# Performance work log

Hardware: AMD Instinct MI355X
Metric: run time of the kernel (lower is better)

The kernel has to match this reference:

```python
"""Hybrid parallel-branch backbone for a flow-matching generator over latent tokens.

Runs DEPTH layers of one trunk. Each layer is a single adaLN-modulated mixer sub-layer.
Three softmax token mixers run in parallel on the same normalised input:
  A: grouped-query attention with per-head QK RMS-norm and 2-D axial rotary positions,
  B: multi-head latent attention (low-rank compressed KV, decoupled 2-D rotary key),
  C: differential attention (difference of two softmax maps, learned lambda, per-head subln).
Each branch output is multiplied by its own SiLU gate path, projected to D_MODEL,
merged by per-channel sigmoid gates, and passed through one output projection.
Context tokens are an un-noised prefix that shares all layer weights, is modulated by
c_ctx, and reads only context keys; latent queries read all context keys plus all
latent keys in one softmax.

Inputs:  x (BATCH, SEQ, D_MODEL), c (BATCH, D_MODEL), ctx (BATCH, CTX_LEN, D_MODEL),
         c_ctx (D_MODEL,), per-layer parameters stacked on a leading DEPTH axis.
Output:  latent stream (BATCH, SEQ, D_MODEL).
"""
import math
import jax
import jax.numpy as jnp
from jax import lax
import numpy as np

D_MODEL = 2048
BATCH = 4
SEQ = 4096
DEPTH = 4

GRID_W = 64
CTX_LEN = 256
Q_BLOCK = 128
ROPE_THETA = 10000.0
EPS = 1e-6

HEAD_DIM = 128
BRANCH_WIDTH = 1024
N_BRANCHES = 3
GQA_HEADS = 8
GQA_KV_HEADS = 2
GQA_GROUP = GQA_HEADS // GQA_KV_HEADS
MLA_HEADS = 8
MLA_NOPE = 128
MLA_ROPE = 64
MLA_V = 128
MLA_KV_RANK = 512
DIFF_HEADS = 8
DIFF_QK = 64
DIFF_V = 128

IN_SIZES = (
    GQA_HEADS * HEAD_DIM,
    GQA_KV_HEADS * HEAD_DIM,
    GQA_KV_HEADS * HEAD_DIM,
    MLA_HEADS * (MLA_NOPE + MLA_ROPE),
    MLA_KV_RANK,
    MLA_ROPE,
    DIFF_HEADS * 2 * DIFF_QK,
    DIFF_HEADS * 2 * DIFF_QK,
    DIFF_HEADS * DIFF_V,
    N_BRANCHES * BRANCH_WIDTH,
    N_BRANCHES * D_MODEL,
)
IN_COLS = sum(IN_SIZES)


def rms_norm(x, w):
    x32 = x.astype(jnp.float32)
    y = x32 * lax.rsqrt(jnp.mean(jnp.square(x32), axis=-1, keepdims=True) + EPS)
    return (y * w.astype(jnp.float32)).astype(x.dtype)


def axial_rope_tables(pos_row, pos_col, rot_dim):
    axis_dim = rot_dim // 2
    inv_freq = ROPE_THETA ** (-jnp.arange(0, axis_dim, 2, dtype=jnp.float32) / axis_dim)
    ang_r = pos_row[:, None] * inv_freq
    ang_c = pos_col[:, None] * inv_freq
    ang = jnp.concatenate([ang_r, ang_r, ang_c, ang_c], axis=-1)
    return jnp.cos(ang), jnp.sin(ang)


def rotate_half(x):
    x1, x2 = jnp.split(x, 2, axis=-1)
    return jnp.concatenate([-x2, x1], axis=-1)


def apply_axial_rope(x, tab):
    cos, sin = tab
    shape = (cos.shape[0],) + (1,) * (x.ndim - 3) + (cos.shape[1],)
    cos = cos.reshape(shape).astype(x.dtype)
    sin = sin.reshape(shape).astype(x.dtype)
    xr, xc = jnp.split(x, 2, axis=-1)
    rot = jnp.concatenate([rotate_half(xr), rotate_half(xc)], axis=-1)
    return x * cos + rot * sin


def attn_probs(q, k):
    s = jnp.einsum('bqhgd,bkhd->bhgqk', q.astype(jnp.float32), k.astype(jnp.float32))
    return jax.nn.softmax(s * (q.shape[-1] ** -0.5), axis=-1)


def attn_apply(p, v):
    return jnp.einsum('bhgqk,bkhd->bqhgd', p.astype(v.dtype), v)


def sweep_query_blocks(fn, qs):
    b, n = qs[0].shape[:2]
    nblk = n // Q_BLOCK
    to_blocks = lambda a: jnp.moveaxis(a.reshape((b, nblk, Q_BLOCK) + a.shape[2:]), 1, 0)
    from_blocks = lambda a: jnp.moveaxis(a, 0, 1).reshape((b, n) + a.shape[3:])
    out = lax.map(fn, tuple(to_blocks(q) for q in qs))
    return jax.tree_util.tree_map(from_blocks, out)


def stream_qkv(h, p, tabs):
    b, n, _ = h.shape
    splits = [int(i) for i in np.cumsum(IN_SIZES)[:-1]]
    (gq, gk, gv, mq, mckv, mkr, dq, dk, dv, gate_in, merge_in) = jnp.split(h @ p['w_in'], splits, axis=-1)
    gq = rms_norm(gq.reshape(b, n, GQA_KV_HEADS, GQA_GROUP, HEAD_DIM), p['gqa_q_norm'])
    gk = rms_norm(gk.reshape(b, n, GQA_KV_HEADS, HEAD_DIM), p['gqa_k_norm'])
    gv = gv.reshape(b, n, GQA_KV_HEADS, HEAD_DIM)
    mq = mq.reshape(b, n, MLA_HEADS, 1, MLA_NOPE + MLA_ROPE)
    mq_nope = rms_norm(mq[..., :MLA_NOPE], p['mla_q_nope_norm'])
    mq_rope = rms_norm(mq[..., MLA_NOPE:], p['mla_q_rope_norm'])
    c_kv = rms_norm(mckv, p['mla_kv_norm'])
    mk_nope = rms_norm((c_kv @ p['mla_w_uk']).reshape(b, n, MLA_HEADS, MLA_NOPE), p['mla_k_nope_norm'])
    mv = (c_kv @ p['mla_w_uv']).reshape(b, n, MLA_HEADS, MLA_V)
    mk_rope = rms_norm(mkr, p['mla_k_rope_norm'])[:, :, None, :]
    dq = rms_norm(dq.reshape(b, n, DIFF_HEADS, 2, DIFF_QK), p['diff_q_norm'])
    dk = rms_norm(dk.reshape(b, n, DIFF_HEADS, 2, DIFF_QK), p['diff_k_norm'])
    dv = dv.reshape(b, n, DIFF_HEADS, DIFF_V)
    if tabs is not None:
        gq = apply_axial_rope(gq, tabs[HEAD_DIM])
        gk = apply_axial_rope(gk, tabs[HEAD_DIM])
        mq_rope = apply_axial_rope(mq_rope, tabs[MLA_ROPE])
        mk_rope = apply_axial_rope(mk_rope, tabs[MLA_ROPE])
        dq = apply_axial_rope(dq, tabs[DIFF_QK])
        dk = apply_axial_rope(dk, tabs[DIFF_QK])
    mq = jnp.concatenate([mq_nope, mq_rope], axis=-1)
    mk = jnp.concatenate([mk_nope, jnp.broadcast_to(mk_rope, (b, n, MLA_HEADS, MLA_ROPE))], axis=-1)
    queries = (gq, mq, dq[:, :, :, 0:1, :], dq[:, :, :, 1:2, :])
    kv = (gk, gv, mk, mv, dk[:, :, :, 0, :], dk[:, :, :, 1, :], dv)
    return queries, kv, gate_in, merge_in


def attend_all(queries, kv, lam):
    gq, mq, dq1, dq2 = queries
    gk, gv, mk, mv, dk1, dk2, dv = kv
    o_a = attn_apply(attn_probs(gq, gk), gv)
    o_b = attn_apply(attn_probs(mq, mk), mv)
    o_c = attn_apply(attn_probs(dq1, dk1) - lam * attn_probs(dq2, dk2), dv)
    return o_a, o_b, o_c


def merge_branches(outs, gate_in, merge_in, p, lam_init):
    o_a, o_b, o_c = outs
    b, n = gate_in.shape[:2]
    o_c = rms_norm(o_c.reshape(b, n, DIFF_HEADS, DIFF_V), p['diff_subln']) * (1.0 - lam_init)
    branches = (o_a.reshape(b, n, BRANCH_WIDTH), o_b.reshape(b, n, BRANCH_WIDTH), o_c.reshape(b, n, BRANCH_WIDTH))
    g = jnp.split(jax.nn.silu(gate_in), N_BRANCHES, axis=-1)
    m = jnp.split(jax.nn.sigmoid(merge_in + p['b_merge']), N_BRANCHES, axis=-1)
    y = (m[0] * ((branches[0] * g[0]) @ p['w_br_gqa'])
         + m[1] * ((branches[1] * g[1]) @ p['w_br_mla'])
         + m[2] * ((branches[2] * g[2]) @ p['w_br_diff']))
    return y @ p['w_out']


def setup_inputs(seed: int = 0) -> dict:
    key = jax.random.key(seed)
    ks = jax.random.split(key, 32)
    counter = iter(range(32))

    def nrm(shape, scale):
        return jax.random.normal(ks[next(counter)], shape, jnp.float32) * scale

    def gain(dim):
        return 1.0 + nrm((DEPTH, dim), 0.02)

    L = DEPTH
    return {
        'x': nrm((BATCH, SEQ, D_MODEL), 1.0),
        'c': nrm((BATCH, D_MODEL), 1.0),
        'ctx': nrm((BATCH, CTX_LEN, D_MODEL), 1.0),
        'c_ctx': nrm((D_MODEL,), 1.0),
        'norm_w': gain(D_MODEL),
        'w_ada': nrm((L, D_MODEL, 3 * D_MODEL), 0.5 * D_MODEL ** -0.5),
        'b_ada': nrm((L, 3 * D_MODEL), 0.01),
        'w_in': nrm((L, D_MODEL, IN_COLS), D_MODEL ** -0.5),
        'b_merge': nrm((L, N_BRANCHES * D_MODEL), 0.01),
        'gqa_q_norm': gain(HEAD_DIM),
        'gqa_k_norm': gain(HEAD_DIM),
        'mla_q_nope_norm': gain(MLA_NOPE),
        'mla_q_rope_norm': gain(MLA_ROPE),
        'mla_kv_norm': gain(MLA_KV_RANK),
        'mla_w_uk': nrm((L, MLA_KV_RANK, MLA_HEADS * MLA_NOPE), MLA_KV_RANK ** -0.5),
        'mla_w_uv': nrm((L, MLA_KV_RANK, MLA_HEADS * MLA_V), MLA_KV_RANK ** -0.5),
        'mla_k_nope_norm': gain(MLA_NOPE),
        'mla_k_rope_norm': gain(MLA_ROPE),
        'diff_q_norm': gain(DIFF_QK),
        'diff_k_norm': gain(DIFF_QK),
        'diff_lambda_q1': nrm((L, DIFF_QK), 0.1),
        'diff_lambda_k1': nrm((L, DIFF_QK), 0.1),
        'diff_lambda_q2': nrm((L, DIFF_QK), 0.1),
        'diff_lambda_k2': nrm((L, DIFF_QK), 0.1),
        'diff_subln': gain(DIFF_V),
        'w_br_gqa': nrm((L, BRANCH_WIDTH, D_MODEL), BRANCH_WIDTH ** -0.5),
        'w_br_mla': nrm((L, BRANCH_WIDTH, D_MODEL), BRANCH_WIDTH ** -0.5),
        'w_br_diff': nrm((L, BRANCH_WIDTH, D_MODEL), BRANCH_WIDTH ** -0.5),
        'w_out': nrm((L, D_MODEL, D_MODEL), D_MODEL ** -0.5),
    }


def reference(x, c, ctx, c_ctx, norm_w, w_ada, b_ada, w_in, b_merge,
              gqa_q_norm, gqa_k_norm,
              mla_q_nope_norm, mla_q_rope_norm, mla_kv_norm, mla_w_uk, mla_w_uv,
              mla_k_nope_norm, mla_k_rope_norm,
              diff_q_norm, diff_k_norm, diff_lambda_q1, diff_lambda_k1,
              diff_lambda_q2, diff_lambda_k2, diff_subln,
              w_br_gqa, w_br_mla, w_br_diff, w_out):
    n = x.shape[1]
    rows = n // GRID_W
    pos_row = jnp.repeat(jnp.arange(rows, dtype=jnp.float32), GRID_W)
    pos_col = jnp.tile(jnp.arange(GRID_W, dtype=jnp.float32), rows)
    tabs = {d: axial_rope_tables(pos_row, pos_col, d) for d in (HEAD_DIM, MLA_ROPE, DIFF_QK)}

    silu_c = jax.nn.silu(c)
    silu_cc = jax.nn.silu(c_ctx)
    for l in range(DEPTH):
        p = dict(
            w_in=w_in[l], b_merge=b_merge[l],
            gqa_q_norm=gqa_q_norm[l], gqa_k_norm=gqa_k_norm[l],
            mla_q_nope_norm=mla_q_nope_norm[l], mla_q_rope_norm=mla_q_rope_norm[l],
            mla_kv_norm=mla_kv_norm[l], mla_w_uk=mla_w_uk[l], mla_w_uv=mla_w_uv[l],
            mla_k_nope_norm=mla_k_nope_norm[l], mla_k_rope_norm=mla_k_rope_norm[l],
            diff_q_norm=diff_q_norm[l], diff_k_norm=diff_k_norm[l], diff_subln=diff_subln[l],
            w_br_gqa=w_br_gqa[l], w_br_mla=w_br_mla[l], w_br_diff=w_br_diff[l], w_out=w_out[l],
        )
        shift, scale, gate = jnp.split(silu_c @ w_ada[l] + b_ada[l], 3, axis=-1)
        shift_c, scale_c, gate_c = jnp.split(silu_cc @ w_ada[l] + b_ada[l], 3, axis=-1)
        h_lat = rms_norm(x, norm_w[l]) * (1.0 + scale[:, None, :]) + shift[:, None, :]
        h_ctx = rms_norm(ctx, norm_w[l]) * (1.0 + scale_c) + shift_c

        q_lat, kv_lat, gate_lat, merge_lat = stream_qkv(h_lat, p, tabs)
        q_ctx, kv_ctx, gate_ctx, merge_ctx = stream_qkv(h_ctx, p, None)

        lam_init = 0.8 - 0.6 * math.exp(-0.3 * l)
        lam = (jnp.exp(jnp.sum(diff_lambda_q1[l].astype(jnp.float32) * diff_lambda_k1[l].astype(jnp.float32)))
               - jnp.exp(jnp.sum(diff_lambda_q2[l].astype(jnp.float32) * diff_lambda_k2[l].astype(jnp.float32)))
               + lam_init)

        kv_all = tuple(jnp.concatenate([kc, kl], axis=1) for kc, kl in zip(kv_ctx, kv_lat))
        o_lat = sweep_query_blocks(lambda qb: attend_all(qb, kv_all, lam), q_lat)
        out_lat = merge_branches(o_lat, gate_lat, merge_lat, p, lam_init)
        if l < DEPTH - 1:
            o_ctx = attend_all(q_ctx, kv_ctx, lam)
            out_ctx = merge_branches(o_ctx, gate_ctx, merge_ctx, p, lam_init)
            ctx = ctx + gate_c * out_ctx
        x = x + gate[:, None, :] * out_lat
    return x
```

## Files before the change

### kernel.hip

```cpp
#include <hip/hip_runtime.h>
#include <hip/hip_cooperative_groups.h>
#include <cstdio>
#include <cstdint>
namespace cg = cooperative_groups;

#ifndef MK_MASK
#define MK_MASK 127
#endif
#ifndef MK_ATYPE
#define MK_ATYPE 7
#endif
#ifndef MK_G1T
#define MK_G1T 127
#endif
#ifndef MK_COOP
#define MK_COOP 1
#endif

#define LAS __attribute__((address_space(3)))
typedef unsigned short bf16_t;
typedef short bf16x8 __attribute__((ext_vector_type(8)));
typedef short s16x4 __attribute__((ext_vector_type(4)));
typedef float f32x4 __attribute__((ext_vector_type(4)));
typedef float f32x16 __attribute__((ext_vector_type(16)));
typedef unsigned u32x4 __attribute__((ext_vector_type(4)));
typedef unsigned u32x2 __attribute__((ext_vector_type(2)));

constexpr int DM = 2048, NBATCH = 4, SEQ = 4096, CTXL = 256, DEPTH = 4;
constexpr int MLAT = NBATCH * SEQ, MCTX = NBATCH * CTXL, MTOT = MLAT + MCTX;
constexpr int INC = 15936, NIN = 16128;
constexpr float EPS = 1e-6f;
constexpr int NPH = 1 + 6 * DEPTH;

constexpr size_t alignup(size_t x) { return (x + 255) / 256 * 256; }
constexpr size_t WS_MOD = 0;
constexpr size_t WS_TC64 = WS_MOD + alignup((size_t)DEPTH * 5 * 6144 * 4);
constexpr size_t WS_TS64 = WS_TC64 + 4096, WS_TC128 = WS_TS64 + 4096, WS_TS128 = WS_TC128 + 8192;
constexpr size_t WS_LAM = WS_TS128 + 8192;
constexpr size_t WS_WIN = WS_LAM + 256;
constexpr size_t WS_WUP = WS_WIN + (size_t)DEPTH * NIN * DM * 2;
constexpr size_t WS_WBR = WS_WUP + (size_t)DEPTH * 2048 * 512 * 2;
constexpr size_t WS_WOUT = WS_WBR + (size_t)DEPTH * 2048 * 3072 * 2;
constexpr size_t WS_H = WS_WOUT + (size_t)DEPTH * 2048 * 2048 * 2;
constexpr size_t WS_QA = WS_H + (size_t)MTOT * 2048 * 2;
constexpr size_t WS_KA = WS_QA + (size_t)MTOT * 1024 * 2;
constexpr size_t WS_VA = WS_KA + (size_t)MTOT * 256 * 2;
constexpr size_t WS_QB = WS_VA + (size_t)MTOT * 256 * 2;
constexpr size_t WS_KB = WS_QB + (size_t)MTOT * 1536 * 2;
constexpr size_t WS_CKV = WS_KB + (size_t)MTOT * 1536 * 2;
constexpr size_t WS_VB = WS_CKV + (size_t)MTOT * 512 * 2;
constexpr size_t WS_QC = WS_VB + (size_t)MTOT * 1024 * 2;
constexpr size_t WS_KC = WS_QC + (size_t)MTOT * 1024 * 2;
constexpr size_t WS_VC = WS_KC + (size_t)MTOT * 1024 * 2;
constexpr size_t WS_GATE = WS_VC + (size_t)MTOT * 1024 * 2;
// ... 432 lines not shown
    unsigned b0 = cvt_pk_bf16(P[BASE + 4], P[BASE + 5]), b1 = cvt_pk_bf16(P[BASE + 6], P[BASE + 7]);                              \
    auto r0 = __builtin_amdgcn_permlane32_swap(a0, b0, false, false); auto r1 = __builtin_amdgcn_permlane32_swap(a1, b1, false, false); \
    u32x4 w = {r0[0], r1[0], r0[1], r1[1]}; OUT = *reinterpret_cast<bf16x8*>(&w); } while (0)
    PK4(p0, 0, pa0); PK4(p0, 8, pa1); PK4(p1, 0, pa2); PK4(p1, 8, pa3);
#undef PK4
}
template <int DQK>
__device__ __forceinline__ void qkt(f32x16& p0, f32x16& p1, const LAS char* Ks, const bf16x8 (&qr)[DQK / 16], int r32, int hi) {
    constexpr int RB = DQK * 2;
    p0 = f32x16{}; p1 = f32x16{};
#pragma unroll
    for (int d0 = 0; d0 < DQK / 16; ++d0) { const int cb = (d0 * 16 + hi * 8) * 2;
        const bf16x8 b0 = *(const LAS bf16x8*)(Ks + kswz<RB>(r32, cb));
        const bf16x8 b1 = *(const LAS bf16x8*)(Ks + kswz<RB>(32 + r32, cb));
        p0 = __builtin_amdgcn_mfma_f32_32x32x16_bf16(b0, qr[d0], p0, 0, 0, 0);
        p1 = __builtin_amdgcn_mfma_f32_32x32x16_bf16(b1, qr[d0], p1, 0, 0, 0); }
}
constexpr int V_BYTES = 64 * 128 * 2, K_OFF = 2 * V_BYTES, K_STRIDE = 64 * 192 * 2, LI_OFF = K_OFF + 2 * K_STRIDE;

template <int DQK, bool DOUBLE>
__device__ __forceinline__ void attn_pass(const bf16_t* __restrict__ Q, int ldq, const bf16_t* __restrict__ Kg, int ldk, const bf16_t* __restrict__ Vg, int ldv,
                                          int rowc, int rowl, int NT, float C, float nMB, f32x16 (&o)[4], float& l_reg, LAS char* lds, int tid) {
    constexpr int RB = DQK * 2, NCH = DQK / 8, NLD = NCH / 8;
    const int wid = tid >> 6, lane = tid & 63, r32 = lane & 31, hi = lane >> 5;
    LAS char* V_lds = lds; LAS char* K_lds = lds + K_OFF;
    bf16x8 qr[DQK / 16];
    { const bf16_t* Qw = Q + (size_t)(wid * 32 + r32) * ldq + hi * 8;
#pragma unroll
      for (int d0 = 0; d0 < DQK / 16; ++d0) qr[d0] = *(const bf16x8*)(Qw + d0 * 16); }
#pragma unroll
    for (int d = 0; d < 4; ++d) o[d] = f32x16{};
    l_reg = 0.f;
    const int sr = tid >> 4, sc = (tid & 15) * 8, vst0 = v_st(sr, sc), vst1 = v_st(32 + sr, sc);
    int krow[NLD], kcol[NLD], kst[NLD];
#pragma unroll
    for (int i = 0; i < NLD; ++i) { const int id = tid + 512 * i; krow[i] = id / NCH; kcol[i] = (id % NCH) * 8; kst[i] = kswz<RB>(krow[i], kcol[i] * 2); }
    const unsigned vb0 = (unsigned)(uintptr_t)V_lds + v_rd_base(lane);
    bf16x8 vs0, vs1, ks[NLD];
#define KROW0(j) ((j) < 4 ? rowc + 64 * (j) : rowl + 64 * ((j) - 4))
#define SLOAD(j) do { const size_t _r0 = (size_t)KROW0(j); vs0 = *(const bf16x8*)(Vg + (_r0 + sr) * ldv + sc); vs1 = *(const bf16x8*)(Vg + (_r0 + 32 + sr) * ldv + sc); \
    _Pragma("unroll") for (int _i = 0; _i < NLD; ++_i) ks[_i] = *(const bf16x8*)(Kg + (_r0 + krow[_i]) * ldk + kcol[_i]); } while (0)
#define SWRITE(b) do { *(LAS bf16x8*)(V_lds + (b) * V_BYTES + vst0) = vs0; *(LAS bf16x8*)(V_lds + (b) * V_BYTES + vst1) = vs1; \
    _Pragma("unroll") for (int _i = 0; _i < NLD; ++_i) *(LAS bf16x8*)(K_lds + (b) * K_STRIDE + kst[_i]) = ks[_i]; } while (0)
    bf16x8 pa0, pa1, pa2, pa3;
    __syncthreads();
    if constexpr (!DOUBLE) {
        f32x16 p0, p1;
        SLOAD(0); SWRITE(0); __syncthreads();
        for (int j = 0; j < NT; ++j) {
            const int b = j & 1;
            if (j + 1 < NT) SLOAD(j + 1);
            SBAR(); qkt<DQK>(p0, p1, K_lds + b * K_STRIDE, qr, r32, hi);
            partialSM(p0, p1, C, nMB); finishSM(p0, p1, l_reg, pa0, pa1, pa2, pa3); SBAR();
            pv_d0(o, vb0 + b * V_BYTES, pa0, pa1, pa2, pa3);
            if (j + 1 < NT) SWRITE(b ^ 1);
            __syncthreads();
        }
    } else {
    f32x16 pA0, pA1, pB0, pB1;
    SLOAD(0); SWRITE(0); __syncthreads();
    qkt<DQK>(pA0, pA1, K_lds, qr, r32, hi); partialSM(pA0, pA1, C, nMB);
    SLOAD(1); SWRITE(1); __syncthreads();
    for (int j = 1; j + 1 < NT; j += 2) {
        SBAR(); qkt<DQK>(pB0, pB1, K_lds + K_STRIDE, qr, r32, hi);
        finishSM(pA0, pA1, l_reg, pa0, pa1, pa2, pa3); SBAR();
        SLOAD(j + 1); SBAR();
        pv_d0(o, vb0, pa0, pa1, pa2, pa3); partialSM(pB0, pB1, C, nMB);
        __syncthreads(); SWRITE(0); __syncthreads();
        SBAR(); qkt<DQK>(pA0, pA1, K_lds, qr, r32, hi);
        finishSM(pB0, pB1, l_reg, pa0, pa1, pa2, pa3); SBAR();
        SLOAD(j + 2); SBAR();
        pv_d0(o, vb0 + V_BYTES, pa0, pa1, pa2, pa3); partialSM(pA0, pA1, C, nMB);
        __syncthreads(); SWRITE(1); __syncthreads();
    }
    SBAR(); qkt<DQK>(pB0, pB1, K_lds + K_STRIDE, qr, r32, hi);
    finishSM(pA0, pA1, l_reg, pa0, pa1, pa2, pa3); SBAR();
    pv_d0(o, vb0, pa0, pa1, pa2, pa3); partialSM(pB0, pB1, C, nMB);
    finishSM(pB0, pB1, l_reg, pa0, pa1, pa2, pa3); SBAR();
    pv_d0(o, vb0 + V_BYTES, pa0, pa1, pa2, pa3);
    }
#undef KROW0
#undef SLOAD
#undef SWRITE
}
__device__ __forceinline__ void row_recip(float l_reg, float (&rli)[16], LAS float* li, int r32, int hi) {
    if (hi == 0) li[r32] = l_reg;
    asm volatile("s_waitcnt lgkmcnt(0)" ::: "memory");
#pragma unroll
    for (int r = 0; r < 16; ++r) rli[r] = __builtin_amdgcn_rcpf(li[crow(r, hi)]);
    asm volatile("s_waitcnt lgkmcnt(0)" ::: "memory");
}
}

struct AttnBufs { const bf16_t *QA, *KA, *VA, *QB, *KB, *VB, *QC, *KC, *VC, *GATE; bf16_t* BR; float* SCR; const float* lamv; const float* subln; float lam_init; };

__device__ __forceinline__ void attn_item(const AttnBufs& T, int type, int b, int h, int qrow0, int NT, LAS char* lds, int tid_) {
    asm volatile("" : "+v"(tid_));
    const int tid = tid_, wid = tid >> 6, lane = tid & 63, r32 = lane & 31, hi = lane >> 5;
    const int rowc = MLAT + b * CTXL, rowl = b * SEQ;
    LAS float* li = (LAS float*)(lds + att::LI_OFF) + wid * 64;
    constexpr float LOG2E = 1.4426950408889634f;
    f32x16 o[4]; float l_reg; float rli[16];
    const size_t orow0 = (size_t)qrow0 + wid * 32;
    if (type == 0 && (MK_ATYPE & 1)) {
        att::attn_pass<128, true>(T.QA + (size_t)qrow0 * 1024 + h * 128, 1024, T.KA + (h >> 2) * 128, 256, T.VA + (h >> 2) * 128, 256, rowc, rowl, NT,
                            0.08838834764831845f * LOG2E, T.lamv[1], o, l_reg, lds, tid);
    } else if (type == 1 && (MK_ATYPE & 2)) {
        att::attn_pass<192, false>(T.QB + (size_t)qrow0 * 1536 + h * 192, 1536, T.KB + h * 192, 1536, T.VB + h * 128, 1024, rowc, rowl, NT,
                            0.07216878364870323f * LOG2E, T.lamv[2], o, l_reg, lds, tid);
    } else if (MK_ATYPE & 4) {
        att::attn_pass<64, true>(T.QC + (size_t)qrow0 * 1024 + h * 128, 1024, T.KC + h * 128, 1024, T.VC + h * 128, 1024, rowc, rowl, NT,
                           0.125f * LOG2E, T.lamv[3], o, l_reg, lds, tid);
        att::row_recip(l_reg, rli, li, r32, hi);
        f32x4* scr = (f32x4*)(T.SCR + ((size_t)blockIdx.x * 512 + tid) * 64);
#pragma unroll
        for (int d0 = 0; d0 < 4; ++d0)
#pragma unroll
            for (int q = 0; q < 4; ++q) scr[d0 * 4 + q] = (f32x4){o[d0][q * 4] * rli[q * 4], o[d0][q * 4 + 1] * rli[q * 4 + 1], o[d0][q * 4 + 2] * rli[q * 4 + 2], o[d0][q * 4 + 3] * rli[q * 4 + 3]};
        att::attn_pass<64, true>(T.QC + (size_t)qrow0 * 1024 + h * 128 + 64, 1024, T.KC + h * 128 + 64, 1024, T.VC + h * 128, 1024, rowc, rowl, NT,
                           0.125f * LOG2E, T.lamv[3], o, l_reg, lds, tid);
    }
    att::row_recip(l_reg, rli, li, r32, hi);
    if (type == 2) {
        const float lam = T.lamv[0];
        const f32x4* scr = (const f32x4*)(T.SCR + ((size_t)blockIdx.x * 512 + tid) * 64);
#pragma unroll
        for (int d0 = 0; d0 < 4; ++d0)
#pragma unroll
            for (int q = 0; q < 4; ++q) { const f32x4 a = scr[d0 * 4 + q];
#pragma unroll
                for (int j = 0; j < 4; ++j) o[d0][q * 4 + j] = a[j] - lam * (o[d0][q * 4 + j] * rli[q * 4 + j]); }
    } else {
#pragma unroll
        for (int d0 = 0; d0 < 4; ++d0)
#pragma unroll
            for (int r = 0; r < 16; ++r) o[d0][r] *= rli[r];
    }
    __syncthreads();
    LAS float* stg = (LAS float*)(lds + wid * 16896);
#pragma unroll
    for (int d0 = 0; d0 < 4; ++d0)
#pragma unroll
        for (int r = 0; r < 16; ++r) stg[att::crow(r, hi) * 132 + d0 * 32 + r32] = o[d0][r];
    asm volatile("s_waitcnt lgkmcnt(0)" ::: "memory");
    {
        const int rr = lane >> 5, c4 = (lane & 31) * 4;
        const int col = type * 1024 + h * 128 + c4;
        f32x4 wsub = {1.f, 1.f, 1.f, 1.f};
        if (type == 2) { wsub = *(const f32x4*)(T.subln + c4) * (1.f - T.lam_init); }
        const bf16_t* gp = T.GATE + (orow0 + rr) * 3072 + col; bf16_t* op = T.BR + (orow0 + rr) * 3072 + col;
#pragma unroll 4
        for (int i = 0; i < 16; ++i) {
            f32x4 v = *(const LAS f32x4*)(stg + (2 * i + rr) * 132 + c4);
            const u32x2 gg = *(const u32x2*)(gp + (size_t)i * 2 * 3072);
            if (type == 2) {
                float s = (v[0] * v[0] + v[1] * v[1]) + (v[2] * v[2] + v[3] * v[3]);
                s += __shfl_xor(s, 1); s += __shfl_xor(s, 2); s += __shfl_xor(s, 4); s += __shfl_xor(s, 8); s += __shfl_xor(s, 16);
                v = v * (rsqrtf(s * (1.f / 128.f) + EPS)) * wsub;
            }
            u32x2 w; w.x = cvt_pk_bf16(v[0] * bf2f(gg.x & 0xffffu), v[1] * bf2f(gg.x >> 16)); w.y = cvt_pk_bf16(v[2] * bf2f(gg.y & 0xffffu), v[3] * bf2f(gg.y >> 16));
            *(u32x2*)(op + (size_t)i * 2 * 3072) = w;
        }
    }
}

__device__ __forceinline__ void transpose_item(const float* __restrict__ W, int ldw, int k0, int srccol, const float* __restrict__ kscale,
                                               bf16_t* __restrict__ WT, int ldt, int n0, int kdst0, LAS float* scr, int lane) {
#pragma unroll 8
    for (int i = 0; i < 32; ++i) { const int kk = 2 * i + (lane >> 5);
        float v = srccol >= 0 ? W[(size_t)(k0 + kk) * ldw + srccol] : 0.f;
        if (kscale) v *= kscale[k0 + kk];
        scr[kk * 33 + (lane & 31)] = v; }
    asm volatile("s_waitcnt lgkmcnt(0)" ::: "memory");
    const int c = lane & 7;
#pragma unroll
    for (int j = 0; j < 4; ++j) { const int n = (lane >> 3) + 8 * j; const LAS float* s = scr + (8 * c) * 33 + n;
        u32x4 o; o.x = cvt_pk_bf16(s[0 * 33], s[1 * 33]); o.y = cvt_pk_bf16(s[2 * 33], s[3 * 33]); o.z = cvt_pk_bf16(s[4 * 33], s[5 * 33]); o.w = cvt_pk_bf16(s[6 * 33], s[7 * 33]);
// ... 2 lines not shown
}
__device__ const float INVF32[16] = {1.000000000e+00f, 5.623413324e-01f, 3.162277639e-01f, 1.778279394e-01f, 1.000000015e-01f, 5.623413250e-02f, 3.162277490e-02f, 1.778279431e-02f,
    9.999999776e-03f, 5.623413250e-03f, 3.162277630e-03f, 1.778279431e-03f, 1.000000047e-03f, 5.623413017e-04f, 3.162277571e-04f, 1.778279402e-04f};
__device__ const float INVF64[32] = {1.000000000e+00f, 7.498942614e-01f, 5.623413324e-01f, 4.216965139e-01f, 3.162277639e-01f, 2.371373773e-01f, 1.778279394e-01f, 1.333521307e-01f,
    1.000000015e-01f, 7.498941571e-02f, 5.623413250e-02f, 4.216965288e-02f, 3.162277490e-02f, 2.371373773e-02f, 1.778279431e-02f, 1.333521493e-02f, 9.999999776e-03f, 7.498941850e-03f,
    5.623413250e-03f, 4.216964822e-03f, 3.162277630e-03f, 2.371373586e-03f, 1.778279431e-03f, 1.333521446e-03f, 1.000000047e-03f, 7.498942432e-04f, 5.623413017e-04f, 4.216965172e-04f,
    3.162277571e-04f, 2.371373703e-04f, 1.778279402e-04f, 1.333521504e-04f};
__device__ __forceinline__ void sincos_d(double x, float& s, float& c) {
    const double twopi = 6.283185307179586476925;
    const double k = __builtin_rint(x / twopi), r = x - k * twopi, r2 = r * r;
    double st = r, ct = 1.0, ss = r, cs = 1.0;
    for (int n = 1; n <= 16; ++n) { ct *= -r2 / (double)((2 * n - 1) * (2 * n)); st *= -r2 / (double)((2 * n) * (2 * n + 1)); cs += ct; ss += st; }
    s = (float)ss; c = (float)cs;
}
__device__ __forceinline__ float absmax_n(const float* w, int n) { float m = 0.f; for (int i = 0; i < n; ++i) m = fmaxf(m, fabsf(w[i])); return m; }

struct Args { const float* in[29]; float* out; unsigned char* ws; int ph_lo, ph_hi, coop, pad; };

__global__ void __launch_bounds__(512, 2) mega_fwd(Args args) {
    extern __shared__ __attribute__((aligned(16))) unsigned char lds_raw[];
    LAS unsigned char* lds = (LAS unsigned char*)lds_raw;
    const int G = gridDim.x, bx = blockIdx.x;
    const int vcu = (G % 8 == 0) ? (bx % 8) * (G / 8) + bx / 8 : bx;
    unsigned char* ws = args.ws;
    float* MOD = (float*)(ws + WS_MOD);
    float* TC64 = (float*)(ws + WS_TC64); float* TS64 = (float*)(ws + WS_TS64); float* TC128 = (float*)(ws + WS_TC128); float* TS128 = (float*)(ws + WS_TS128);
    float* LAM = (float*)(ws + WS_LAM);
    bf16_t* WIN = (bf16_t*)(ws + WS_WIN); bf16_t* WUP = (bf16_t*)(ws + WS_WUP); bf16_t* WBR = (bf16_t*)(ws + WS_WBR); bf16_t* WOUT = (bf16_t*)(ws + WS_WOUT);
    bf16_t* H = (bf16_t*)(ws + WS_H); bf16_t* QA = (bf16_t*)(ws + WS_QA); bf16_t* KA = (bf16_t*)(ws + WS_KA); bf16_t* VA = (bf16_t*)(ws + WS_VA);
    bf16_t* QB = (bf16_t*)(ws + WS_QB); bf16_t* KB = (bf16_t*)(ws + WS_KB); bf16_t* CKV = (bf16_t*)(ws + WS_CKV); bf16_t* VB = (bf16_t*)(ws + WS_VB);
    bf16_t* QC = (bf16_t*)(ws + WS_QC); bf16_t* KC = (bf16_t*)(ws + WS_KC); bf16_t* VC = (bf16_t*)(ws + WS_VC);
    bf16_t* GATE = (bf16_t*)(ws + WS_GATE); bf16_t* MRG = (bf16_t*)(ws + WS_MRG); bf16_t* BR = (bf16_t*)(ws + WS_BR); bf16_t* Y = (bf16_t*)(ws + WS_Y);
    float* SS = (float*)(ws + WS_SS); float* CTXW = (float*)(ws + WS_CTXW); float* SCR = (float*)(ws + WS_SCR);
    LAS float* xch = (LAS float*)(lds + XCH_OFF);

    for (int ph = args.ph_lo; ph < args.ph_hi; ++ph) {
        int tid = threadIdx.x; asm volatile("" : "+v"(tid));
        const int lane = tid & 63, wave = __builtin_amdgcn_readfirstlane(tid >> 6);
        if (ph == 0 && (MK_MASK & 1)) {
            {
                LAS float* sc = (LAS float*)lds;
                LAS float* red = (LAS float*)(lds + 65536);
                for (int i = tid; i < 5 * DM; i += 512) { const float v = i < 4 * DM ? args.in[1][i] : args.in[3][i - 4 * DM]; sc[i] = silu_f(v); }
                __syncthreads();
                for (int it = bx; it < DEPTH * 96; it += G) {
                    const int l = it / 96, n0 = (it % 96) * 64;
                    const float* W = args.in[5] + (size_t)l * DM * 6144 + n0 + lane;
                    float a0 = 0.f, a1 = 0.f, a2 = 0.f, a3 = 0.f, a4 = 0.f;
                    const int kb = wave * 256;
// ... 36 lines not shown
                    if (r < I_IN) { const int nb = r % (NIN / 32), kb = r / (NIN / 32); const int n0 = nb * 32;
                        transpose_item(args.in[7] + (size_t)l * DM * INC, INC, kb * 64, in_src_col(n0 + (lane & 31)), nullptr, WIN + (size_t)l * NIN * DM, DM, n0, 0, scr, lane); continue; }
                    r -= I_IN;
                    if (r < I_UP) { const int nb = r % 64, kb = r / 64; const int n0 = nb * 32; const int sc_ = up_src_col(n0 + (lane & 31));
                        const float* W = (sc_ < 1024 ? args.in[14] : args.in[15]) + (size_t)l * 512 * 1024;
                        transpose_item(W, 1024, kb * 64, sc_ & 1023, args.in[13] + l * 512, WUP + (size_t)l * 2048 * 512, 512, n0, 0, scr, lane); continue; }
                    r -= I_UP;
                    if (r < I_BR) { const int br = r / (16 * 64), r2 = r % (16 * 64); const int nb = r2 % 64, kb = r2 / 64; const int n0 = nb * 32;
                        transpose_item(args.in[25 + br] + (size_t)l * 1024 * DM, DM, kb * 64, n0 + (lane & 31), nullptr, WBR + (size_t)l * 2048 * 3072, 3072, n0, br * 1024, scr, lane); continue; }
                    r -= I_BR;
                    { const int nb = r % 64, kb = r / 64; const int n0 = nb * 32;
                      transpose_item(args.in[28] + (size_t)l * DM * DM, DM, kb * 64, n0 + (lane & 31), nullptr, WOUT + (size_t)l * DM * DM, DM, n0, 0, scr, lane); }
                }
            }
        } else {
            const int l = (ph - 1) / 6, st = (ph - 1) % 6;
            const float* xsrc = (l == 0) ? args.in[0] : args.out;
            const float* csrc = (l == 0) ? args.in[2] : CTXW;
            const float* modl = MOD + (size_t)l * 5 * 6144;
            const int Mrows = (l == DEPTH - 1) ? MLAT : MTOT;
            if (st == 0 && (MK_MASK & 2)) {
                const float* nw = args.in[4] + (size_t)l * DM;
                for (int row = bx * 8 + wave; row < MTOT; row += G * 8) {
                    const bool lat = row < MLAT; const int mi = lat ? (row >> 12) : 4;
                    const f32x4* xr = (const f32x4*)(lat ? xsrc + (size_t)row * DM : csrc + (size_t)(row - MLAT) * DM) + lane;
                    f32x4 v[8]; float s = 0.f;
#pragma unroll
                    for (int j = 0; j < 8; ++j) { v[j] = xr[64 * j]; s += (v[j][0] * v[j][0] + v[j][1] * v[j][1]) + (v[j][2] * v[j][2] + v[j][3] * v[j][3]); }
                    const float rinv = rsqrtf(wave_sum(s) * (1.f / DM) + EPS);
                    const f32x4* sh = (const f32x4*)(modl + mi * 6144) + lane; const f32x4* scl = (const f32x4*)(modl + mi * 6144 + DM) + lane; const f32x4* nwp = (const f32x4*)nw + lane;
                    u32x2* o8 = (u32x2*)(H + (size_t)row * DM) + lane;
// ... 26 lines not shown
                        else { const int c = it - 1536; type = c >> 5; b = (c >> 3) & 3; h = c & 7; qrow0 = MLAT + b * CTXL; NT = 4; }
                    }
                    attn_item(T, type, b, h, qrow0, NT, (LAS char*)lds, tid);
                }
                __syncthreads();
            } else if (st == 4 && (MK_MASK & 32)) {
                pg8::Gemm g{BR, WBR + (size_t)l * 2048 * 3072, Mrows, 2048, 3072}; pg8::StaticOrder S; S.init(Mrows, 2048, G, bx);
                EpiBr E{MRG, Y};
                pg8::gemm_phase<EpiBr>(lds, g, S, E, tid);
            } else if (MK_MASK & 64) {
                pg8::Gemm g{Y, WOUT + (size_t)l * DM * DM, Mrows, DM, DM}; pg8::StaticOrder S; S.init(Mrows, DM, G, bx);
                EpiOut E{xsrc, csrc, args.out, CTXW, modl};
                pg8::gemm_phase<EpiOut>(lds, g, S, E, tid);
            }
        }
        if (ph + 1 < args.ph_hi) { if (args.coop) cg::this_grid().sync(); }
    }
}

extern "C" void kernel_launch(void* const* d_in, const int* in_sizes, int n_in, void* d_out, int out_size, void* d_ws, size_t ws_size, hipStream_t stream) {
    static int grid = 0;
    if (grid == 0) {
        if (n_in != 29 || in_sizes[0] != MLAT * DM || out_size != MLAT * DM || ws_size < WS_END) {
            fprintf(stderr, "kernel_launch: unexpected shapes: n_in %d in0 %d out %d ws %zu (need %zu)\n", n_in, n_in > 0 ? in_sizes[0] : -1, out_size, ws_size, (size_t)WS_END); grid = -1; return; }
        int dev = 0, cus = 0, per_cu = 0;
        if (hipGetDevice(&dev) != hipSuccess || hipDeviceGetAttribute(&cus, hipDeviceAttributeMultiprocessorCount, dev) != hipSuccess) { grid = -1; return; }
        if (hipFuncSetAttribute((const void*)mega_fwd, hipFuncAttributeMaxDynamicSharedMemorySize, LDS_BYTES) != hipSuccess) { fprintf(stderr, "kernel_launch: hipFuncSetAttribute failed\n"); grid = -1; return; }
        if (hipOccupancyMaxActiveBlocksPerMultiprocessor(&per_cu, (const void*)mega_fwd, 512, LDS_BYTES) != hipSuccess || per_cu < 1) { fprintf(stderr, "kernel_launch: occupancy query gives %d\n", per_cu); per_cu = 1; }
        (void)hipGetLastError();
        grid = cus * 1;
    }
    if (grid < 0) return;
    Args a{};
    for (int i = 0; i < 29; ++i) a.in[i] = (const float*)d_in[i];
    a.out = (float*)d_out; a.ws = (unsigned char*)d_ws;
#if MK_COOP
    a.ph_lo = 0; a.ph_hi = NPH; a.coop = 1;
    void* kargs[] = {&a};
    hipError_t e = hipLaunchCooperativeKernel((const void*)mega_fwd, dim3(grid), dim3(512), kargs, LDS_BYTES, stream);
    if (e != hipSuccess) fprintf(stderr, "kernel_launch: cooperative launch failed: %s (grid %d)\n", hipGetErrorString(e), grid);
#else
    for (int ph = 0; ph < NPH; ++ph) {
        a.ph_lo = ph; a.ph_hi = ph + 1; a.coop = 0;
        hipLaunchKernelGGL(mega_fwd, dim3(grid), dim3(512), LDS_BYTES, stream, a);
    }
    const hipError_t le = hipPeekAtLastError();
    if (le != hipSuccess) fprintf(stderr, "kernel_launch: launch failed: %s\n", hipGetErrorName(le));
#endif
}
```

Baseline: 12.54 ms.

## Use direct-to-LDS triple-buffered attention loads and a hierarchical XCD grid barrier

Attention K/V tiles now go straight from global memory into LDS through global_load_lds with a three-deep buffer ring, replacing the register-staged double buffer. The goal is to cut VGPR pressure and LDS write instructions and to keep more loads in flight. GQA and differential attention now default to the single-pass rather than the double-pipelined variant. The attention epilogue is split into templated per-type code. After phase 0, the cooperative grid sync is replaced by a custom two-level barrier that counts per XCD using atomics. That barrier carries a spin timeout and needs a memset before each launch, which is a risk to correctness and hangs.

```diff
diff --git a/kernel.hip b/kernel.hip
--- a/kernel.hip
+++ b/kernel.hip
@@ -12,6 +12,24 @@
 #endif
 #ifndef MK_G1T
 #define MK_G1T 127
+#endif
+#ifndef ATT_SD_A
+#define ATT_SD_A 2
+#endif
+#ifndef ATT_SD_B
+#define ATT_SD_B 1
+#endif
+#ifndef ATT_SD_C
+#define ATT_SD_C 2
+#endif
+#ifndef ATT_DBL_B
+#define ATT_DBL_B true
+#endif
+#ifndef ATT_DBL
+#define ATT_DBL false
+#endif
+#ifndef QKT_GRP
+#define QKT_GRP 0
 #endif
 #ifndef MK_COOP
 #define MK_COOP 1
@@ -30,14 +48,19 @@
 constexpr int MLAT = NBATCH * SEQ, MCTX = NBATCH * CTXL, MTOT = MLAT + MCTX;
 constexpr int INC = 15936, NIN = 16128;
 constexpr float EPS = 1e-6f;
-constexpr int NPH = 1 + 6 * DEPTH;
+#ifndef MK_REP_ST
+#define MK_REP_ST -1
+#endif
+constexpr int PPL = 6 + (MK_REP_ST >= 0 ? 1 : 0);
+constexpr int NPH = 1 + PPL * DEPTH;
 
 constexpr size_t alignup(size_t x) { return (x + 255) / 256 * 256; }
 constexpr size_t WS_MOD = 0;
 constexpr size_t WS_TC64 = WS_MOD + alignup((size_t)DEPTH * 5 * 6144 * 4);
 constexpr size_t WS_TS64 = WS_TC64 + 4096, WS_TC128 = WS_TS64 + 4096, WS_TS128 = WS_TC128 + 8192;
 constexpr size_t WS_LAM = WS_TS128 + 8192;
-constexpr size_t WS_WIN = WS_LAM + 256;
+constexpr size_t WS_BAR = WS_LAM + 256;
+constexpr size_t WS_WIN = WS_BAR + 16384;
 constexpr size_t WS_WUP = WS_WIN + (size_t)DEPTH * NIN * DM * 2;
 constexpr size_t WS_WBR = WS_WUP + (size_t)DEPTH * 2048 * 512 * 2;
 constexpr size_t WS_WOUT = WS_WBR + (size_t)DEPTH * 2048 * 3072 * 2;
@@ -500,15 +523,16 @@
         const bf16x8 b0 = *(const LAS bf16x8*)(Ks + kswz<RB>(r32, cb));
         const bf16x8 b1 = *(const LAS bf16x8*)(Ks + kswz<RB>(32 + r32, cb));
         p0 = __builtin_amdgcn_mfma_f32_32x32x16_bf16(b0, qr[d0], p0, 0, 0, 0);
-        p1 = __builtin_amdgcn_mfma_f32_32x32x16_bf16(b1, qr[d0], p1, 0, 0, 0); }
-}
-constexpr int V_BYTES = 64 * 128 * 2, K_OFF = 2 * V_BYTES, K_STRIDE = 64 * 192 * 2, LI_OFF = K_OFF + 2 * K_STRIDE;
+        p1 = __builtin_amdgcn_mfma_f32_32x32x16_bf16(b1, qr[d0], p1, 0, 0, 0);
+        if (QKT_GRP > 0 && (d0 % QKT_GRP) == QKT_GRP - 1 && d0 + 1 < DQK / 16) SBAR(); }
+}
+constexpr int V_BYTES = 64 * 128 * 2, K_OFF = 3 * V_BYTES, K_STRIDE = 64 * 192 * 2, LI_OFF = K_OFF + 3 * K_STRIDE;
 
 template <int DQK, bool DOUBLE>
 __device__ __forceinline__ void attn_pass(const bf16_t* __restrict__ Q, int ldq, const bf16_t* __restrict__ Kg, int ldk, const bf16_t* __restrict__ Vg, int ldv,
                                           int rowc, int rowl, int NT, float C, float nMB, f32x16 (&o)[4], float& l_reg, LAS char* lds, int tid) {
     constexpr int RB = DQK * 2, NCH = DQK / 8, NLD = NCH / 8;
-    const int wid = tid >> 6, lane = tid & 63, r32 = lane & 31, hi = lane >> 5;
+    const int wid = __builtin_amdgcn_readfirstlane(tid >> 6), lane = tid & 63, r32 = lane & 31, hi = lane >> 5;
     LAS char* V_lds = lds; LAS char* K_lds = lds + K_OFF;
     bf16x8 qr[DQK / 16];
     { const bf16_t* Qw = Q + (size_t)(wid * 32 + r32) * ldq + hi * 8;
@@ -517,57 +541,55 @@
 #pragma unroll
     for (int d = 0; d < 4; ++d) o[d] = f32x16{};
     l_reg = 0.f;
-    const int sr = tid >> 4, sc = (tid & 15) * 8, vst0 = v_st(sr, sc), vst1 = v_st(32 + sr, sc);
-    int krow[NLD], kcol[NLD], kst[NLD];
-#pragma unroll
-    for (int i = 0; i < NLD; ++i) { const int id = tid + 512 * i; krow[i] = id / NCH; kcol[i] = (id % NCH) * 8; kst[i] = kswz<RB>(krow[i], kcol[i] * 2); }
+    int vrow[2], vcol[2], krow[NLD], kcol[NLD];
+#pragma unroll
+    for (int i = 0; i < 2; ++i) { const int q = tid + 512 * i, sub = q >> 5, within = q & 31, kk = (sub >> 2) * 8 + (within >> 2);
+        vrow[i] = (kk & ~0xC) | ((kk & 4) << 1) | ((kk & 8) >> 1); vcol[i] = (sub & 3) * 32 + (within & 3) * 8; }
+#pragma unroll
+    for (int i = 0; i < NLD; ++i) { const int q = tid + 512 * i, row = q / NCH, chp = q % NCH; const int x = (RB == 256) ? (row & 7) : ((row >> 1) & 7);
+        krow[i] = row; kcol[i] = (chp ^ x) * 8; }
     const unsigned vb0 = (unsigned)(uintptr_t)V_lds + v_rd_base(lane);
-    bf16x8 vs0, vs1, ks[NLD];
 #define KROW0(j) ((j) < 4 ? rowc + 64 * (j) : rowl + 64 * ((j) - 4))
-#define SLOAD(j) do { const size_t _r0 = (size_t)KROW0(j); vs0 = *(const bf16x8*)(Vg + (_r0 + sr) * ldv + sc); vs1 = *(const bf16x8*)(Vg + (_r0 + 32 + sr) * ldv + sc); \
-    _Pragma("unroll") for (int _i = 0; _i < NLD; ++_i) ks[_i] = *(const bf16x8*)(Kg + (_r0 + krow[_i]) * ldk + kcol[_i]); } while (0)
-#define SWRITE(b) do { *(LAS bf16x8*)(V_lds + (b) * V_BYTES + vst0) = vs0; *(LAS bf16x8*)(V_lds + (b) * V_BYTES + vst1) = vs1; \
-    _Pragma("unroll") for (int _i = 0; _i < NLD; ++_i) *(LAS bf16x8*)(K_lds + (b) * K_STRIDE + kst[_i]) = ks[_i]; } while (0)
+#define DMA(j, b) do { const size_t _r0 = (size_t)KROW0(j); \
+    _Pragma("unroll") for (int _i = 0; _i < 2; ++_i) __builtin_amdgcn_global_load_lds((const unsigned*)(Vg + (_r0 + vrow[_i]) * ldv + vcol[_i]), (LAS unsigned*)(V_lds + (b) * V_BYTES + wid * 1024 + _i * 8192), 16, 0, 0); \
+    _Pragma("unroll") for (int _i = 0; _i < NLD; ++_i) __builtin_amdgcn_global_load_lds((const unsigned*)(Kg + (_r0 + krow[_i]) * ldk + kcol[_i]), (LAS unsigned*)(K_lds + (b) * K_STRIDE + wid * 1024 + _i * 8192), 16, 0, 0); } while (0)
+#define VMW0() asm volatile("s_waitcnt vmcnt(0)" ::: "memory")
     bf16x8 pa0, pa1, pa2, pa3;
     __syncthreads();
+    DMA(0, 0); DMA(1, 1); VMW0(); __syncthreads();
     if constexpr (!DOUBLE) {
         f32x16 p0, p1;
-        SLOAD(0); SWRITE(0); __syncthreads();
+        DMA(2, 2);
+        int bc = 0, bn = 1, bf = 2;
         for (int j = 0; j < NT; ++j) {
-            const int b = j & 1;
-            if (j + 1 < NT) SLOAD(j + 1);
-            SBAR(); qkt<DQK>(p0, p1, K_lds + b * K_STRIDE, qr, r32, hi);
+            SBAR(); qkt<DQK>(p0, p1, K_lds + bc * K_STRIDE, qr, r32, hi);
             partialSM(p0, p1, C, nMB); finishSM(p0, p1, l_reg, pa0, pa1, pa2, pa3); SBAR();
-            pv_d0(o, vb0 + b * V_BYTES, pa0, pa1, pa2, pa3);
-            if (j + 1 < NT) SWRITE(b ^ 1);
-            __syncthreads();
+            pv_d0(o, vb0 + bc * V_BYTES, pa0, pa1, pa2, pa3);
+            if (j + 1 < NT) { VMW0(); __syncthreads(); if (j + 3 < NT) DMA(j + 3, bc); }
+            { const int _t = bc; bc = bn; bn = bf; bf = _t; }
         }
     } else {
     f32x16 pA0, pA1, pB0, pB1;
-    SLOAD(0); SWRITE(0); __syncthreads();
     qkt<DQK>(pA0, pA1, K_lds, qr, r32, hi); partialSM(pA0, pA1, C, nMB);
-    SLOAD(1); SWRITE(1); __syncthreads();
-    for (int j = 1; j + 1 < NT; j += 2) {
-        SBAR(); qkt<DQK>(pB0, pB1, K_lds + K_STRIDE, qr, r32, hi);
-        finishSM(pA0, pA1, l_reg, pa0, pa1, pa2, pa3); SBAR();
-        SLOAD(j + 1); SBAR();
-        pv_d0(o, vb0, pa0, pa1, pa2, pa3); partialSM(pB0, pB1, C, nMB);
-        __syncthreads(); SWRITE(0); __syncthreads();
-        SBAR(); qkt<DQK>(pA0, pA1, K_lds, qr, r32, hi);
-        finishSM(pB0, pB1, l_reg, pa0, pa1, pa2, pa3); SBAR();
-        SLOAD(j + 2); SBAR();
-        pv_d0(o, vb0 + V_BYTES, pa0, pa1, pa2, pa3); partialSM(pA0, pA1, C, nMB);
-        __syncthreads(); SWRITE(1); __syncthreads();
-    }
-    SBAR(); qkt<DQK>(pB0, pB1, K_lds + K_STRIDE, qr, r32, hi);
-    finishSM(pA0, pA1, l_reg, pa0, pa1, pa2, pa3); SBAR();
-    pv_d0(o, vb0, pa0, pa1, pa2, pa3); partialSM(pB0, pB1, C, nMB);
+    DMA(2, 2);
+    int bp = 0, bc = 1, bn = 2;
+#define STEP(j, PC0, PC1, PP0, PP1) do { \
+        SBAR(); qkt<DQK>(PC0, PC1, K_lds + bc * K_STRIDE, qr, r32, hi); \
+        finishSM(PP0, PP1, l_reg, pa0, pa1, pa2, pa3); SBAR(); \
+        pv_d0(o, vb0 + bp * V_BYTES, pa0, pa1, pa2, pa3); partialSM(PC0, PC1, C, nMB); \
+        if ((j) + 1 < NT) { VMW0(); __syncthreads(); if ((j) + 2 < NT) DMA((j) + 2, bp); } \
+        { const int _t = bp; bp = bc; bc = bn; bn = _t; } } while (0)
+    for (int j = 1; j < NT; j += 2) {
+        STEP(j, pB0, pB1, pA0, pA1);
+        if (j + 1 < NT) STEP(j + 1, pA0, pA1, pB0, pB1);
+    }
     finishSM(pB0, pB1, l_reg, pa0, pa1, pa2, pa3); SBAR();
-    pv_d0(o, vb0 + V_BYTES, pa0, pa1, pa2, pa3);
+    pv_d0(o, vb0 + bp * V_BYTES, pa0, pa1, pa2, pa3);
     }
 #undef KROW0
-#undef SLOAD
-#undef SWRITE
+#undef DMA
+#undef VMW0
+#undef STEP
 }
 __device__ __forceinline__ void row_recip(float l_reg, float (&rli)[16], LAS float* li, int r32, int hi) {
     if (hi == 0) li[r32] = l_reg;
@@ -580,22 +602,64 @@
 
 struct AttnBufs { const bf16_t *QA, *KA, *VA, *QB, *KB, *VB, *QC, *KC, *VC, *GATE; bf16_t* BR; float* SCR; const float* lamv; const float* subln; float lam_init; };
 
+template <bool SUBLN>
+__device__ __forceinline__ void attn_out(const AttnBufs& T, f32x16 (&o)[4], int type, int h, size_t orow0, LAS char* lds, int wid, int lane, int r32, int hi) {
+    __syncthreads();
+    LAS float* stg = (LAS float*)(lds + wid * 16896);
+#pragma unroll
+    for (int d0 = 0; d0 < 4; ++d0)
+#pragma unroll
+        for (int r = 0; r < 16; ++r) stg[att::crow(r, hi) * 132 + d0 * 32 + r32] = o[d0][r];
+    asm volatile("s_waitcnt lgkmcnt(0)" ::: "memory");
+    const int rr = lane >> 5, c4 = (lane & 31) * 4;
+    const int col = type * 1024 + h * 128 + c4;
+    f32x4 wsub = {1.f, 1.f, 1.f, 1.f};
+    if (SUBLN) { wsub = *(const f32x4*)(T.subln + c4) * (1.f - T.lam_init); }
+    const bf16_t* gp = T.GATE + (orow0 + rr) * 3072 + col; bf16_t* op = T.BR + (orow0 + rr) * 3072 + col;
+#pragma unroll 4
+    for (int i = 0; i < 16; ++i) {
+        f32x4 v = *(const LAS f32x4*)(stg + (2 * i + rr) * 132 + c4);
+        const u32x2 gg = *(const u32x2*)(gp + (size_t)i * 2 * 3072);
+        if (SUBLN) {
+            float s = (v[0] * v[0] + v[1] * v[1]) + (v[2] * v[2] + v[3] * v[3]);
+            s += __shfl_xor(s, 1); s += __shfl_xor(s, 2); s += __shfl_xor(s, 4); s += __shfl_xor(s, 8); s += __shfl_xor(s, 16);
+            v = v * (rsqrtf(s * (1.f / 128.f) + EPS)) * wsub;
+        }
+        u32x2 w; w.x = cvt_pk_bf16(v[0] * bf2f(gg.x & 0xffffu), v[1] * bf2f(gg.x >> 16)); w.y = cvt_pk_bf16(v[2] * bf2f(gg.y & 0xffffu), v[3] * bf2f(gg.y >> 16));
+        *(u32x2*)(op + (size_t)i * 2 * 3072) = w;
+    }
+}
+
 __device__ __forceinline__ void attn_item(const AttnBufs& T, int type, int b, int h, int qrow0, int NT, LAS char* lds, int tid_) {
     asm volatile("" : "+v"(tid_));
-    const int tid = tid_, wid = tid >> 6, lane = tid & 63, r32 = lane & 31, hi = lane >> 5;
+    const int tid = tid_, wid = __builtin_amdgcn_readfirstlane(tid >> 6), lane = tid & 63, r32 = lane & 31, hi = lane >> 5;
     const int rowc = MLAT + b * CTXL, rowl = b * SEQ;
     LAS float* li = (LAS float*)(lds + att::LI_OFF) + wid * 64;
     constexpr float LOG2E = 1.4426950408889634f;
-    f32x16 o[4]; float l_reg; float rli[16];
     const size_t orow0 = (size_t)qrow0 + wid * 32;
     if (type == 0 && (MK_ATYPE & 1)) {
-        att::attn_pass<128, true>(T.QA + (size_t)qrow0 * 1024 + h * 128, 1024, T.KA + (h >> 2) * 128, 256, T.VA + (h >> 2) * 128, 256, rowc, rowl, NT,
+        f32x16 o[4]; float l_reg; float rli[16];
+        att::attn_pass<128, ATT_DBL>(T.QA + (size_t)qrow0 * 1024 + h * 128, 1024, T.KA + (h >> 2) * 128, 256, T.VA + (h >> 2) * 128, 256, rowc, rowl, NT,
                             0.08838834764831845f * LOG2E, T.lamv[1], o, l_reg, lds, tid);
+        att::row_recip(l_reg, rli, li, r32, hi);
+#pragma unroll
+        for (int d0 = 0; d0 < 4; ++d0)
+#pragma unroll
+            for (int r = 0; r < 16; ++r) o[d0][r] *= rli[r];
+        attn_out<false>(T, o, 0, h, orow0, lds, wid, lane, r32, hi);
     } else if (type == 1 && (MK_ATYPE & 2)) {
+        f32x16 o[4]; float l_reg; float rli[16];
         att::attn_pass<192, false>(T.QB + (size_t)qrow0 * 1536 + h * 192, 1536, T.KB + h * 192, 1536, T.VB + h * 128, 1024, rowc, rowl, NT,
                             0.07216878364870323f * LOG2E, T.lamv[2], o, l_reg, lds, tid);
+        att::row_recip(l_reg, rli, li, r32, hi);
+#pragma unroll
+        for (int d0 = 0; d0 < 4; ++d0)
+#pragma unroll
+            for (int r = 0; r < 16; ++r) o[d0][r] *= rli[r];
+        attn_out<false>(T, o, 1, h, orow0, lds, wid, lane, r32, hi);
     } else if (MK_ATYPE & 4) {
-        att::attn_pass<64, true>(T.QC + (size_t)qrow0 * 1024 + h * 128, 1024, T.KC + h * 128, 1024, T.VC + h * 128, 1024, rowc, rowl, NT,
+        f32x16 o[4]; float l_reg; float rli[16];
+        att::attn_pass<64, ATT_DBL>(T.QC + (size_t)qrow0 * 1024 + h * 128, 1024, T.KC + h * 128, 1024, T.VC + h * 128, 1024, rowc, rowl, NT,
                            0.125f * LOG2E, T.lamv[3], o, l_reg, lds, tid);
         att::row_recip(l_reg, rli, li, r32, hi);
         f32x4* scr = (f32x4*)(T.SCR + ((size_t)blockIdx.x * 512 + tid) * 64);
@@ -603,50 +667,17 @@
         for (int d0 = 0; d0 < 4; ++d0)
 #pragma unroll
             for (int q = 0; q < 4; ++q) scr[d0 * 4 + q] = (f32x4){o[d0][q * 4] * rli[q * 4], o[d0][q * 4 + 1] * rli[q * 4 + 1], o[d0][q * 4 + 2] * rli[q * 4 + 2], o[d0][q * 4 + 3] * rli[q * 4 + 3]};
-        att::attn_pass<64, true>(T.QC + (size_t)qrow0 * 1024 + h * 128 + 64, 1024, T.KC + h * 128 + 64, 1024, T.VC + h * 128, 1024, rowc, rowl, NT,
+        att::attn_pass<64, ATT_DBL>(T.QC + (size_t)qrow0 * 1024 + h * 128 + 64, 1024, T.KC + h * 128 + 64, 1024, T.VC + h * 128, 1024, rowc, rowl, NT,
                            0.125f * LOG2E, T.lamv[3], o, l_reg, lds, tid);
-    }
-    att::row_recip(l_reg, rli, li, r32, hi);
-    if (type == 2) {
+        att::row_recip(l_reg, rli, li, r32, hi);
         const float lam = T.lamv[0];
-        const f32x4* scr = (const f32x4*)(T.SCR + ((size_t)blockIdx.x * 512 + tid) * 64);
 #pragma unroll
         for (int d0 = 0; d0 < 4; ++d0)
 #pragma unroll
             for (int q = 0; q < 4; ++q) { const f32x4 a = scr[d0 * 4 + q];
 #pragma unroll
                 for (int j = 0; j < 4; ++j) o[d0][q * 4 + j] = a[j] - lam * (o[d0][q * 4 + j] * rli[q * 4 + j]); }
-    } else {
-#pragma unroll
-        for (int d0 = 0; d0 < 4; ++d0)
-#pragma unroll
-            for (int r = 0; r < 16; ++r) o[d0][r] *= rli[r];
-    }
-    __syncthreads();
-    LAS float* stg = (LAS float*)(lds + wid * 16896);
-#pragma unroll
-    for (int d0 = 0; d0 < 4; ++d0)
-#pragma unroll
-        for (int r = 0; r < 16; ++r) stg[att::crow(r, hi) * 132 + d0 * 32 + r32] = o[d0][r];
-    asm volatile("s_waitcnt lgkmcnt(0)" ::: "memory");
-    {
-        const int rr = lane >> 5, c4 = (lane & 31) * 4;
-        const int col = type * 1024 + h * 128 + c4;
-        f32x4 wsub = {1.f, 1.f, 1.f, 1.f};
-        if (type == 2) { wsub = *(const f32x4*)(T.subln + c4) * (1.f - T.lam_init); }
-        const bf16_t* gp = T.GATE + (orow0 + rr) * 3072 + col; bf16_t* op = T.BR + (orow0 + rr) * 3072 + col;
-#pragma unroll 4
-        for (int i = 0; i < 16; ++i) {
-            f32x4 v = *(const LAS f32x4*)(stg + (2 * i + rr) * 132 + c4);
-            const u32x2 gg = *(const u32x2*)(gp + (size_t)i * 2 * 3072);
-            if (type == 2) {
-                float s = (v[0] * v[0] + v[1] * v[1]) + (v[2] * v[2] + v[3] * v[3]);
-                s += __shfl_xor(s, 1); s += __shfl_xor(s, 2); s += __shfl_xor(s, 4); s += __shfl_xor(s, 8); s += __shfl_xor(s, 16);
-                v = v * (rsqrtf(s * (1.f / 128.f) + EPS)) * wsub;
-            }
-            u32x2 w; w.x = cvt_pk_bf16(v[0] * bf2f(gg.x & 0xffffu), v[1] * bf2f(gg.x >> 16)); w.y = cvt_pk_bf16(v[2] * bf2f(gg.y & 0xffffu), v[3] * bf2f(gg.y >> 16));
-            *(u32x2*)(op + (size_t)i * 2 * 3072) = w;
-        }
+        attn_out<true>(T, o, 2, h, orow0, lds, wid, lane, r32, hi);
     }
 }
 
@@ -679,6 +710,75 @@
     s = (float)ss; c = (float)cs;
 }
 __device__ __forceinline__ float absmax_n(const float* w, int n) { float m = 0.f; for (int i = 0; i < n; ++i) m = fmaxf(m, fabsf(w[i])); return m; }
+
+typedef unsigned v4u_unused_t;
+#define XB_TMO      128
+#define XB_XCNT(j)  (256  + 64 * (j))
+#define XB_XSUB(j)  (1280 + 64 * (j))
+#define XB_XGEN(j)  (2304 + 64 * (j))
+#define XB_TOP      3328
+#define XB_TOPGEN   3392
+#define XCD_BAR_WORDS 3456
+#define XB_SPIN_CAP (1u << 18)
+
+__device__ __forceinline__ unsigned xb_ld(unsigned* p)              { return __hip_atomic_load(p, __ATOMIC_RELAXED, __HIP_MEMORY_SCOPE_AGENT); }
+__device__ __forceinline__ unsigned xb_add(unsigned* p, unsigned v) { return __hip_atomic_fetch_add(p, v, __ATOMIC_RELAXED, __HIP_MEMORY_SCOPE_AGENT); }
+__device__ __forceinline__ unsigned xb_xcc_id() { return (unsigned)__builtin_amdgcn_s_getreg((3 << 11) | 20) & 0xFu; }
+#define XB_SPIN(cond, bar) do { unsigned _sp = 0; while (cond) { __builtin_amdgcn_s_sleep(1); \
+    if ((++_sp & 255u) == 0u) { if (xb_ld(&(bar)[XB_TMO])) break; if (_sp > XB_SPIN_CAP) { atomicAdd(&(bar)[XB_TMO], 1u); break; } } } } while (0)
+
+struct XcdBarrier {
+    unsigned* bar; unsigned x;
+    volatile LAS unsigned* st;
+};
+
+__device__ __forceinline__ XcdBarrier xcd_barrier_post(unsigned* bar, volatile LAS unsigned* st) {
+    XcdBarrier b; b.bar = bar; b.x = xb_xcc_id(); b.st = st;
+    if (threadIdx.x == 0) (void)xb_add(&bar[XB_XCNT(b.x)], 1u);
+    return b;
+}
+__device__ __forceinline__ void xcd_barrier_complete(unsigned* bar, unsigned x, unsigned& nloc, unsigned& nx) {
+    const unsigned G = gridDim.x * gridDim.y * gridDim.z;
+    unsigned sum, cnt, mine, sp = 0u;
+    for (;;) {
+        sum = 0u; cnt = 0u; mine = 0u;
+#pragma unroll
+        for (unsigned j = 0; j < 16; ++j) { const unsigned c = xb_ld(&bar[XB_XCNT(j)]); sum += c; cnt += (c > 0u) ? 1u : 0u; mine = (j == x) ? c : mine; }
+        if (sum == G) break;
+        __builtin_amdgcn_s_sleep(1);
+        if ((++sp & 255u) == 0u) { if (xb_ld(&bar[XB_TMO])) break; if (sp > XB_SPIN_CAP) { atomicAdd(&bar[XB_TMO], 1u); break; } }
+    }
+    nloc = mine > 0u ? mine : 1u; nx = cnt > 0u ? cnt : 1u;
+}
+
+__device__ __forceinline__ void xcd_barrier(const XcdBarrier& b) {
+    asm volatile("s_waitcnt vmcnt(0)" ::: "memory");
+    __syncthreads();
+    if (threadIdx.x == 0) {
+        unsigned* bar = b.bar;
+        __builtin_amdgcn_s_waitcnt(0);
+        unsigned nloc = b.st[0], nx = b.st[1];
+        if (nloc == 0u) { xcd_barrier_complete(bar, b.x, nloc, nx); b.st[0] = nloc; b.st[1] = nx; }
+        const unsigned old = xb_add(&bar[XB_XSUB(b.x)], 1u);
+        const unsigned gen = old / nloc;
+        if (old + 1u == (gen + 1u) * nloc) {
+            __builtin_amdgcn_fence(__ATOMIC_RELEASE, "agent");
+            asm volatile("s_waitcnt vmcnt(0)" ::: "memory");
+            const unsigned og = xb_add(&bar[XB_TOP], 1u);
+            const unsigned tg = og / nx;
+            if (og + 1u == (tg + 1u) * nx) xb_add(&bar[XB_TOPGEN], 1u);
+            else XB_SPIN(xb_ld(&bar[XB_TOPGEN]) == tg, bar);
+            __builtin_amdgcn_fence(__ATOMIC_ACQUIRE, "agent");
+            xb_add(&bar[XB_XGEN(b.x)], 1u);
+            asm volatile("s_waitcnt vmcnt(0)" ::: "memory");
+        } else {
+            XB_SPIN(xb_ld(&bar[XB_XGEN(b.x)]) == gen, bar);
+            __builtin_amdgcn_fence(__ATOMIC_ACQUIRE, "agent");
+            asm volatile("s_waitcnt vmcnt(0)" ::: "memory");
+        }
+    }
+    __syncthreads();
+}
 
 struct Args { const float* in[29]; float* out; unsigned char* ws; int ph_lo, ph_hi, coop, pad; };
 
@@ -698,6 +798,10 @@
     bf16_t* GATE = (bf16_t*)(ws + WS_GATE); bf16_t* MRG = (bf16_t*)(ws + WS_MRG); bf16_t* BR = (bf16_t*)(ws + WS_BR); bf16_t* Y = (bf16_t*)(ws + WS_Y);
     float* SS = (float*)(ws + WS_SS); float* CTXW = (float*)(ws + WS_CTXW); float* SCR = (float*)(ws + WS_SCR);
     LAS float* xch = (LAS float*)(lds + XCH_OFF);
+    volatile LAS unsigned* bst = (volatile LAS unsigned*)(lds + XCH_OFF + 4096);
+    if (threadIdx.x < 2) bst[threadIdx.x] = 0u;
+    __syncthreads();
+    XcdBarrier bar = xcd_barrier_post((unsigned*)(ws + WS_BAR), bst);
 
     for (int ph = args.ph_lo; ph < args.ph_hi; ++ph) {
         int tid = threadIdx.x; asm volatile("" : "+v"(tid));
@@ -764,7 +868,7 @@
                 }
             }
         } else {
-            const int l = (ph - 1) / 6, st = (ph - 1) % 6;
+            const int l = (ph - 1) / PPL, st_ = (ph - 1) % PPL, st = (MK_REP_ST >= 0 && st_ > MK_REP_ST) ? st_ - 1 : st_;
             const float* xsrc = (l == 0) ? args.in[0] : args.out;
             const float* csrc = (l == 0) ? args.in[2] : CTXW;
             const float* modl = MOD + (size_t)l * 5 * 6144;
@@ -821,7 +925,7 @@
                 pg8::gemm_phase<EpiOut>(lds, g, S, E, tid);
             }
         }
-        if (ph + 1 < args.ph_hi) { if (args.coop) cg::this_grid().sync(); }
+        if (ph + 1 < args.ph_hi) { if (args.coop) { if (ph == 0) cg::this_grid().sync(); else xcd_barrier(bar); } }
     }
 }
 
@@ -842,6 +946,7 @@
     for (int i = 0; i < 29; ++i) a.in[i] = (const float*)d_in[i];
     a.out = (float*)d_out; a.ws = (unsigned char*)d_ws;
 #if MK_COOP
+    if (hipMemsetAsync((char*)d_ws + WS_BAR, 0, 16384, stream) != hipSuccess) { fprintf(stderr, "kernel_launch: memset of the barrier words failed\n"); return; }
     a.ph_lo = 0; a.ph_hi = NPH; a.coop = 1;
     void* kargs[] = {&a};
     hipError_t e = hipLaunchCooperativeKernel((const void*)mega_fwd, dim3(grid), dim3(512), kargs, LDS_BYTES, stream);
```

After: 12.12 ms. 3.4% less time.
